# Optimization experiments

Hardware: AMD Instinct MI355X
Metric: run time of the kernel (lower is better)

## Reference

```python
import math
import jax
import jax.numpy as jnp
from jax import lax
import numpy as np

D_MODEL = 2048
BATCH = 1
SEQ = 8192
DEPTH = 4

N_MEM = 256
Q_BLOCK = 128
RMS_EPS = 1e-6
NEG_INF = -1e30
MAX_POS_OFFSET = 1024

S5_WIDTH = 1024
S5_GROUP = 16
S5_GROUPS = S5_WIDTH // S5_GROUP
S5_STATE = 64
S5_DT_MIN = 1e-3
S5_DT_MAX = 1e-1

FOX_HEADS = 8
FOX_HEAD_DIM = 128
FOX_WIDTH = FOX_HEADS * FOX_HEAD_DIM
FOX_FORGET_BIAS = 2.0

MEM_HEADS = 4
MEM_HEAD_DIM = 128
MEM_WIDTH = MEM_HEADS * MEM_HEAD_DIM

MLA_HEADS = 8
MLA_Q_RANK = 512
MLA_KV_RANK = 512
MLA_NOPE = 128
MLA_ROPE = 64
MLA_V = 128
MLA_WIDTH = MLA_HEADS * MLA_V
ROPE_THETA = 10000.0

NSA_HEADS = 8
NSA_KV_GROUPS = 2
NSA_HEAD_DIM = 128
NSA_WIDTH = NSA_HEADS * NSA_HEAD_DIM
NSA_KV = NSA_KV_GROUPS * NSA_HEAD_DIM
NSA_CMP_LEN = 32
NSA_CMP_STRIDE = 16
NSA_CMP_HIDDEN = 256
NSA_SLC_BLOCK = 64
NSA_SLC_TOPK = 16
NSA_WINDOW = 512
FORCE_SCORE = 1e6

T5_BUCKETS = 32
T5_MAX_DIST = 1024

N_EVEN = (DEPTH + 1) // 2
N_ODD = DEPTH // 2
EVEN_SPLITS = (S5_WIDTH, S5_WIDTH, FOX_WIDTH, FOX_WIDTH, FOX_WIDTH, FOX_HEADS, FOX_WIDTH, MEM_WIDTH, MEM_WIDTH)
ODD_SPLITS = (MLA_Q_RANK, MLA_KV_RANK, MLA_ROPE, MLA_WIDTH, NSA_WIDTH, NSA_KV, NSA_KV, NSA_KV, NSA_KV, NSA_KV, NSA_KV, 3 * NSA_HEADS, NSA_WIDTH, MEM_WIDTH, MEM_WIDTH)
EVEN_IN = sum(EVEN_SPLITS)
ODD_IN = sum(ODD_SPLITS)
MIX_WIDTH = S5_WIDTH + FOX_WIDTH + MEM_WIDTH


def rms_norm(x, g):
    xf = x.astype(jnp.float32)
    y = xf * lax.rsqrt(jnp.mean(xf * xf, axis=-1, keepdims=True) + RMS_EPS)
    return (y * g.astype(jnp.float32)).astype(x.dtype)


def split_cols(h, sizes):
    return jnp.split(h, np.cumsum(sizes)[:-1].tolist(), axis=-1)


def rope(x, positions):
    half = x.shape[-1] // 2
    inv_freq = ROPE_THETA ** (-jnp.arange(half, dtype=jnp.float32) / half)
    ang = positions.astype(jnp.float32)[..., None] * inv_freq
    cos = jnp.cos(ang)[:, :, None, :]
    sin = jnp.sin(ang)[:, :, None, :]
    x1 = x[..., :half].astype(jnp.float32)
    x2 = x[..., half:].astype(jnp.float32)
    return jnp.concatenate([x1 * cos - x2 * sin, x1 * sin + x2 * cos], axis=-1).astype(x.dtype)


def t5_bucket(dist):
    n = jnp.maximum(dist, 0)
    max_exact = T5_BUCKETS // 2
    log_ratio = jnp.log(jnp.maximum(n, 1).astype(jnp.float32) / max_exact) / math.log(T5_MAX_DIST / max_exact)
    large = jnp.minimum(max_exact + (log_ratio * (T5_BUCKETS - max_exact)).astype(jnp.int32), T5_BUCKETS - 1)
    return jnp.where(n < max_exact, n, large)


def causal_block_attention(q, k, v, scale, log_decay=None):
    B_, L, H, _ = q.shape
    nblk = L // Q_BLOCK
    k_idx = jnp.arange(L)
    qb = q.reshape(B_, nblk, Q_BLOCK, H, -1).swapaxes(0, 1)
    cb = None if log_decay is None else log_decay.reshape(B_, nblk, Q_BLOCK, H).swapaxes(0, 1)
    ck = None if log_decay is None else log_decay.transpose(0, 2, 1)[:, :, None, :]

    def one_block(args):
        qi, ci, blk = args
        s = jnp.einsum('bqhd,bkhd->bhqk', qi, k, preferred_element_type=jnp.float32) * scale
        if ci is not None:
            s = s + ci.transpose(0, 2, 1)[..., None] - ck
        t = blk * Q_BLOCK + jnp.arange(Q_BLOCK)
        s = jnp.where(k_idx[None, :] <= t[:, None], s, NEG_INF)
        p = jax.nn.softmax(s, axis=-1)
        return jnp.einsum('bhqk,bkhd->bqhd', p.astype(v.dtype), v)

    o = lax.map(one_block, (qb, cb, jnp.arange(nblk)))
    return o.swapaxes(0, 1).reshape(B_, L, H, v.shape[-1])


def memory_attention(q, mem_kv):
    B_, L, _ = q.shape
    M = mem_kv.shape[1]
    qh = q.reshape(B_, L, MEM_HEADS, MEM_HEAD_DIM)
    km, vm = jnp.split(mem_kv, 2, axis=-1)
    km = km.reshape(B_, M, MEM_HEADS, MEM_HEAD_DIM)
    vm = vm.reshape(B_, M, MEM_HEADS, MEM_HEAD_DIM)
    s = jnp.einsum('blhd,bmhd->bhlm', qh, km, preferred_element_type=jnp.float32) * MEM_HEAD_DIM ** -0.5
    p = jax.nn.softmax(s, axis=-1)
    return jnp.einsum('bhlm,bmhd->blhd', p.astype(vm.dtype), vm).reshape(B_, L, MEM_WIDTH)


def s5_mixer(u, lam_re, lam_im, log_dt, b_re, b_im, c_re, c_im, d_skip, w_glu):
    f32 = jnp.float32
    B_, L, _ = u.shape
    uf = u.astype(f32).reshape(B_, L, S5_GROUPS, S5_GROUP)
    dt = jnp.exp(log_dt.astype(f32))[:, None]
    lr = lam_re.astype(f32)
    li = lam_im.astype(f32)
    mag = jnp.exp(lr * dt)
    ab_re = mag * jnp.cos(li * dt)
    ab_im = mag * jnp.sin(li * dt)
    den = lr * lr + li * li
    nr = ab_re - 1.0
    f_re = (nr * lr + ab_im * li) / den
    f_im = (ab_im * lr - nr * li) / den
    br = b_re.astype(f32)
    bim = b_im.astype(f32)
    bb_re = f_re[..., None] * br - f_im[..., None] * bim
    bb_im = f_re[..., None] * bim + f_im[..., None] * br
    bu_re = jnp.einsum('gpc,blgc->blgp', bb_re, uf)
    bu_im = jnp.einsum('gpc,blgc->blgp', bb_im, uf)
    a_re = jnp.broadcast_to(ab_re, bu_re.shape)
    a_im = jnp.broadcast_to(ab_im, bu_im.shape)

    def combine(e1, e2):
        a1r, a1i, b1r, b1i = e1
        a2r, a2i, b2r, b2i = e2
        return (a2r * a1r - a2i * a1i, a2r * a1i + a2i * a1r,
                a2r * b1r - a2i * b1i + b2r, a2r * b1i + a2i * b1r + b2i)

    _, _, xr, xi = lax.associative_scan(combine, (a_re, a_im, bu_re, bu_im), axis=1)
    y = (jnp.einsum('gcp,blgp->blgc', c_re.astype(f32), xr)
         - jnp.einsum('gcp,blgp->blgc', c_im.astype(f32), xi)
         + d_skip.astype(f32) * uf).reshape(B_, L, S5_WIDTH)
    z = jax.nn.gelu(y)
    z = z * jax.nn.sigmoid(z @ w_glu.astype(f32))
    return z.astype(u.dtype)


def mla_attention(c_q, c_kv, k_rope, positions, g_cq, g_ckv, w_uq, w_ukv):
    B_, L, _ = c_q.shape
    q = (rms_norm(c_q, g_cq) @ w_uq).reshape(B_, L, MLA_HEADS, MLA_NOPE + MLA_ROPE)
    q = jnp.concatenate([q[..., :MLA_NOPE], rope(q[..., MLA_NOPE:], positions)], axis=-1)
    kv = (rms_norm(c_kv, g_ckv) @ w_ukv).reshape(B_, L, MLA_HEADS, MLA_NOPE + MLA_V)
    kr = rope(k_rope[:, :, None, :], positions)
    k = jnp.concatenate([kv[..., :MLA_NOPE], jnp.broadcast_to(kr, (B_, L, MLA_HEADS, MLA_ROPE))], axis=-1)
    v = kv[..., MLA_NOPE:]
    o = causal_block_attention(q, k, v, (MLA_NOPE + MLA_ROPE) ** -0.5)
    return o.reshape(B_, L, MLA_WIDTH)


def nsa_attention(q, k_cmp, v_cmp, k_slc, v_slc, k_win, v_win, gate_logits, positions, t5_table, cmp_pe, cmp_w1, cmp_w2):
    f32 = jnp.float32
    B_, L, _ = q.shape
    G = NSA_KV_GROUPS
    R = NSA_HEADS // NSA_KV_GROUPS
    dh = NSA_HEAD_DIM
    scale = dh ** -0.5
    nblk = L // Q_BLOCK
    qh = q.reshape(B_, L, G, R, dh)
    k_cmp, v_cmp, k_slc, v_slc, k_win, v_win = [t.reshape(B_, L, G, dh) for t in (k_cmp, v_cmp, k_slc, v_slc, k_win, v_win)]
    gates = jax.nn.sigmoid(gate_logits.astype(f32)).reshape(B_, L, G, R, 3)

    n_cmp = (L - NSA_CMP_LEN) // NSA_CMP_STRIDE + 1
    cmp_idx = np.arange(n_cmp)[:, None] * NSA_CMP_STRIDE + np.arange(NSA_CMP_LEN)[None, :]

    def compress(t, pe, w1, w2):
        blocks = t[:, cmp_idx] + pe[None, None, :, None, :]
        blocks = blocks.transpose(0, 1, 3, 2, 4).reshape(B_, n_cmp, G, NSA_CMP_LEN * dh)
        return jax.nn.gelu(blocks @ w1) @ w2

    kc = compress(k_cmp, cmp_pe[0], cmp_w1[0], cmp_w2[0])
    vc = compress(v_cmp, cmp_pe[1], cmp_w1[1], cmp_w2[1])
    cmp_end = cmp_idx[:, -1]
    cmp_end_j = jnp.asarray(cmp_end)
    pos_cmp = positions[:, cmp_end]

    n_slc = L // NSA_SLC_BLOCK
    n_top = min(NSA_SLC_TOPK, n_slc)
    cs = np.arange(n_cmp) * NSA_CMP_STRIDE
    ss = np.arange(n_slc) * NSA_SLC_BLOCK
    ov = np.clip(np.minimum(cs[:, None] + NSA_CMP_LEN, ss[None, :] + NSA_SLC_BLOCK) - np.maximum(cs[:, None], ss[None, :]), 0, None) / NSA_CMP_LEN
    overlap = jnp.asarray(ov, jnp.float32)
    k_slc_g = k_slc.transpose(0, 2, 1, 3)
    v_slc_g = v_slc.transpose(0, 2, 1, 3)

    k_win_p = jnp.pad(k_win, ((0, 0), (NSA_WINDOW, 0), (0, 0), (0, 0)))
    v_win_p = jnp.pad(v_win, ((0, 0), (NSA_WINDOW, 0), (0, 0), (0, 0)))
# ... rest of the reference not shown
```

## Files before the change

### kernel.hip

```cpp
#include <hip/hip_runtime.h>
#include <hip/hip_cooperative_groups.h>
#include <cstdio>
#include <cstdint>
namespace cg = cooperative_groups;

typedef unsigned short bf16;
typedef short bf16x8 __attribute__((ext_vector_type(8)));
typedef float f32x16 __attribute__((ext_vector_type(16)));
typedef float f32x4 __attribute__((ext_vector_type(4)));
typedef __bf16 bf2v __attribute__((ext_vector_type(2)));
typedef float f2v __attribute__((ext_vector_type(2)));

#define DI __device__ __forceinline__
#define MFMA32(a, b, c) __builtin_amdgcn_mfma_f32_32x32x16_bf16((a), (b), (c), 0, 0, 0)

#ifndef LB2
#define LB2 2
#endif
#ifndef REP_PH
#define REP_PH -1
#endif
#ifndef PHM
#define PHM 1023
#endif
#ifndef MULTI_LAUNCH
#define MULTI_LAUNCH 0
#endif

constexpr int L = 8192;
constexpr int DM = 2048;
constexpr int NPE = 7296;
constexpr int NPO = 6784;
constexpr int EVEN_IN = 7176;
constexpr int ODD_IN = 6744;
constexpr int MIXW = 2560;
constexpr float LOG2E = 1.4426950408889634f;
constexpr float NEG = -1e30f;
constexpr float EPS = 1e-6f;

constexpr size_t MB = 1024 * 1024;
constexpr size_t WS_WIN = 0;
constexpr size_t WS_WOUT = WS_WIN + 30 * MB;
constexpr size_t WS_WMEM = WS_WOUT + 10 * MB;
constexpr size_t WS_WMISC = WS_WMEM + 4 * MB;
constexpr size_t WS_XN = WS_WMISC + 10 * MB;
constexpr size_t WS_MEMN = WS_XN + 32 * MB;
constexpr size_t WS_P = WS_MEMN + 1 * MB;
constexpr size_t WS_MIXED = WS_P + 114 * MB;
constexpr size_t WS_MEMK = WS_MIXED + 40 * MB;
constexpr size_t WS_MEMVT = WS_MEMK + 256 * 1024;
constexpr size_t WS_ROPEC = WS_MEMVT + 256 * 1024;
constexpr size_t WS_ROPES = WS_ROPEC + 1 * MB;
constexpr size_t WS_FLOG = WS_ROPES + 1 * MB;
constexpr size_t WS_CUML = WS_FLOG + 1 * MB;
constexpr size_t WS_CT = WS_CUML + 256 * 1024;
constexpr size_t WS_S5P = WS_CT + 4096;
constexpr size_t WS_S5E = WS_S5P + 1 * MB;
constexpr size_t WS_CMPB = WS_S5E + 2 * MB;
constexpr size_t WS_CTR = WS_CMPB + 64 * 1024;
constexpr size_t WS_BAR = WS_CTR + 4096;
constexpr size_t WS_POSMAX = WS_BAR + 16384;
constexpr size_t WS_VAR = WS_POSMAX + 4096;
constexpr size_t WS_Z = WS_VAR;
constexpr size_t WS_VTFOX = WS_Z + 16 * MB;
constexpr size_t WS_QMLA = WS_VAR;
constexpr size_t WS_KMLA = WS_QMLA + 24 * MB;
constexpr size_t WS_VTMLA = WS_KMLA + 16 * MB;
constexpr size_t WS_VTSLC = WS_VTMLA + 16 * MB;
constexpr size_t WS_VTWIN = WS_VTSLC + 4 * MB;
constexpr size_t WS_HID = WS_VTWIN + 4 * MB;
constexpr size_t WS_KC = WS_HID + 1 * MB;
constexpr size_t WS_VCT = WS_KC + 256 * 1024;
constexpr size_t WS_NSAO = WS_VCT + 256 * 1024;
constexpr size_t WS_END = WS_NSAO + 32 * MB;
constexpr size_t WM_GLU = 0;
constexpr size_t WM_UQ = 2 * MB;
constexpr size_t WM_UKV = WM_UQ + 1536 * 512 * 2;
constexpr size_t WM_W1 = WM_UKV + 2048 * 512 * 2;
constexpr size_t WM_W2 = WM_W1 + 2 * 256 * 4096 * 2;

constexpr int SM_EXTRA = 73728;
constexpr int SM_TOTAL = 73728 + 1024;

struct Params {
  const float *x, *mem;
  const int* pos;
  const float *norm_g, *mem_norm_g, *final_norm_g, *t5, *w_out, *mem_w_kv, *even_w_in, *lam_re, *lam_im, *log_dt,
      *b_re, *b_im, *c_re, *c_im, *s5_d, *w_glu, *fox_b_f, *odd_w_in, *g_cq, *g_ckv, *w_uq, *w_ukv, *cmp_pe,
      *cmp_w1, *cmp_w2;
  float* out;
  char* ws;
};

DI unsigned pack2(float a, float b) {
  f2v v = {a, b};
  bf2v r = __builtin_convertvector(v, bf2v);
  return __builtin_bit_cast(unsigned, r);
}
DI float bflo(unsigned u) { return __uint_as_float(u << 16); }
DI float bfhi(unsigned u) { return __uint_as_float(u & 0xffff0000u); }
DI float bf2f(bf16 v) { return __uint_as_float(((unsigned)v) << 16); }
DI bf16 f2bf(float f) { return (bf16)(pack2(f, 0.f) & 0xffffu); }
DI int otid() { int z; asm volatile("s_mov_b32 %0, 0" : "=s"(z)); return (int)threadIdx.x + z; }
DI int crow(int i, int h) { return (i & 3) + 8 * (i >> 2) + 4 * h; }
DI float sigm(float x) { return 1.f / (1.f + __expf(-x)); }
DI float silu(float x) { return x * sigm(x); }
DI float gelu_t(float x) {
  float u = 0.7978845608028654f * (x + 0.044715f * x * x * x);
  float e = __expf(2.f * u);
  float t = 1.f - 2.f / (e + 1.f);
  return 0.5f * x * (1.f + t);
}
DI float ex2(float x) { return __builtin_amdgcn_exp2f(x); }
DI float wave_sum(float v) {
#pragma unroll
  for (int o = 32; o > 0; o >>= 1) v += __shfl_xor(v, o);
  return v;
}
DI uint4 pack8(const float* v) {
  uint4 u;
  u.x = pack2(v[0], v[1]); u.y = pack2(v[2], v[3]); u.z = pack2(v[4], v[5]); u.w = pack2(v[6], v[7]);
  return u;
}

struct CvtSeg {
  const float* src; int lds; int sc0; bf16* dst; int dr0; int ncols; int npad; int K; const float* kscale;
};
DI int cvt_count(const CvtSeg& s) { return (s.K >> 6) * (s.npad >> 6); }
DI void cvt_tile(const CvtSeg& s, int tile, char* smem) {
  float* T = (float*)smem;
  const int tid = otid();
  const int nkt = s.K >> 6;
  const int kt = tile % nkt, nt = tile / nkt;
  const int k0 = kt * 64, n0 = nt * 64;
  __syncthreads();
#pragma unroll
  for (int i = 0; i < 4; ++i) {
    const int k = i * 16 + (tid >> 4), n4 = (tid & 15) * 4;
    float4 v = make_float4(0.f, 0.f, 0.f, 0.f);
    if (n0 + n4 < s.ncols) {
      v = *(const float4*)(s.src + (size_t)(k0 + k) * s.lds + s.sc0 + n0 + n4);
      if (s.kscale) { float sc = s.kscale[k0 + k]; v.x *= sc; v.y *= sc; v.z *= sc; v.w *= sc; }
    }
    float* d = T + k * 65 + n4;
    d[0] = v.x; d[1] = v.y; d[2] = v.z; d[3] = v.w;
  }
  __syncthreads();
#pragma unroll
  for (int j = 0; j < 2; ++j) {
    int c = tid + 256 * j;
    int n = c >> 3, kc = (c & 7) * 8;
    float v[8];
#pragma unroll
    for (int e = 0; e < 8; ++e) v[e] = T[(kc + e) * 65 + n];
    *(uint4*)(s.dst + (size_t)(s.dr0 + n0 + n) * s.K + k0 + kc) = pack8(v);
  }
}

enum { SET_IN_EVEN = 0, SET_IN_ODD, SET_OUT, SET_MEM, SET_MISC_EVEN, SET_MISC_ODD };
DI int cvt_nseg(int set) {
  switch (set) {
    case SET_IN_EVEN: return 3;
    case SET_IN_ODD: return 5;
    case SET_OUT: return 1;
    case SET_MEM: return 1;
    case SET_MISC_EVEN: return 1;
    default: return 6;
  }
}
DI CvtSeg cvt_get(const Params& p, int set, int li, int s) {
  CvtSeg r;
  r.kscale = nullptr;
  char* ws = p.ws;
  if (set == SET_IN_EVEN) {
    r.src = p.even_w_in + (size_t)li * DM * EVEN_IN; r.lds = EVEN_IN; r.K = DM; r.dst = (bf16*)(ws + WS_WIN);
    if (s == 0) { r.sc0 = 0; r.dr0 = 0; r.ncols = 5120; r.npad = 5120; }
    else if (s == 1) { r.sc0 = 5128; r.dr0 = 5120; r.ncols = 2048; r.npad = 2048; }
    else { r.sc0 = 5120; r.dr0 = 7168; r.ncols = 8; r.npad = 128; }
  } else if (set == SET_IN_ODD) {
    r.src = p.odd_w_in + (size_t)li * DM * ODD_IN; r.lds = ODD_IN; r.K = DM; r.dst = (bf16*)(ws + WS_WIN);
    if (s == 0) { r.sc0 = 0; r.dr0 = 0; r.ncols = 1024; r.npad = 1024; }
    else if (s == 1) { r.sc0 = 1088; r.dr0 = 1024; r.ncols = 3584; r.npad = 3584; }
    else if (s == 2) { r.sc0 = 4696; r.dr0 = 4608; r.ncols = 2048; r.npad = 2048; }
    else if (s == 3) { r.sc0 = 1024; r.dr0 = 6656; r.ncols = 64; r.npad = 64; }
    else { r.sc0 = 4672; r.dr0 = 6720; r.ncols = 24; r.npad = 64; }
  } else if (set == SET_OUT) {
    r.src = p.w_out + (size_t)li * MIXW * DM; r.lds = DM; r.K = MIXW; r.dst = (bf16*)(ws + WS_WOUT);
    r.sc0 = 0; r.dr0 = 0; r.ncols = DM; r.npad = DM;
  } else if (set == SET_MEM) {
    r.src = p.mem_w_kv + (size_t)li * DM * 1024; r.lds = 1024; r.K = DM; r.dst = (bf16*)(ws + WS_WMEM);
    r.sc0 = 0; r.dr0 = 0; r.ncols = 1024; r.npad = 1024;
  } else if (set == SET_MISC_EVEN) {
    r.src = p.w_glu + (size_t)li * 1024 * 1024; r.lds = 1024; r.K = 1024; r.dst = (bf16*)(ws + WS_WMISC + WM_GLU);
    r.sc0 = 0; r.dr0 = 0; r.ncols = 1024; r.npad = 1024;
  } else {
    r.sc0 = 0; r.dr0 = 0;
    if (s == 0) {
      r.src = p.w_uq + (size_t)li * 512 * 1536; r.lds = 1536; r.K = 512; r.dst = (bf16*)(ws + WS_WMISC + WM_UQ);
      r.ncols = 1536; r.npad = 1536; r.kscale = p.g_cq + li * 512;
    } else if (s == 1) {
      r.src = p.w_ukv + (size_t)li * 512 * 2048; r.lds = 2048; r.K = 512; r.dst = (bf16*)(ws + WS_WMISC + WM_UKV);
      r.ncols = 2048; r.npad = 2048; r.kscale = p.g_ckv + li * 512;
    } else if (s < 4) {
      int which = s - 2;
      r.src = p.cmp_w1 + (size_t)(li * 2 + which) * 4096 * 256; r.lds = 256; r.K = 4096;
      r.dst = (bf16*)(ws + WS_WMISC + WM_W1) + (size_t)which * 256 * 4096; r.ncols = 256; r.npad = 256;
    } else {
      int which = s - 4;
      r.src = p.cmp_w2 + (size_t)(li * 2 + which) * 256 * 128; r.lds = 128; r.K = 256;
      r.dst = (bf16*)(ws + WS_WMISC + WM_W2) + (size_t)which * 128 * 256; r.ncols = 128; r.npad = 128;
    }
  }
  return r;
}
DI int cvt_set_count(const Params& p, int set, int li) {
  int n = 0;
  for (int s = 0; s < cvt_nseg(set); ++s) n += cvt_count(cvt_get(p, set, li, s));
  return n;
}
DI void cvt_set_task(const Params& p, int set, int li, int t, char* smem) {
  const int ns = cvt_nseg(set);
  for (int s = 0; s < ns; ++s) {
    CvtSeg sg = cvt_get(p, set, li, s);
    int c = cvt_count(sg);
    if (t < c) { cvt_tile(sg, t, smem); return; }
    t -= c;
  }
}

DI void norm_row_bf16(const float* __restrict__ src, const float* __restrict__ g, bf16* __restrict__ dst, int lane) {
  float4 v[8];
  float ss = 0.f;
#pragma unroll
  for (int i = 0; i < 8; ++i) {
    v[i] = *(const float4*)(src + (i * 64 + lane) * 4);
    ss += v[i].x * v[i].x + v[i].y * v[i].y + v[i].z * v[i].z + v[i].w * v[i].w;
  }
  ss = wave_sum(ss);
  float r = rsqrtf(ss * (1.f / DM) + EPS);
#pragma unroll
  for (int i = 0; i < 8; ++i) {
    float4 gg = *(const float4*)(g + (i * 64 + lane) * 4);
    uint2 u;
    u.x = pack2(v[i].x * r * gg.x, v[i].y * r * gg.y);
    u.y = pack2(v[i].z * r * gg.z, v[i].w * r * gg.w);
    *(uint2*)(dst + (i * 64 + lane) * 4) = u;
  }
}
DI void norm_row_f32(float* __restrict__ io, const float* __restrict__ g, int lane) {
  float4 v[8];
  float ss = 0.f;
#pragma unroll
  for (int i = 0; i < 8; ++i) {
    v[i] = *(const float4*)(io + (i * 64 + lane) * 4);
    ss += v[i].x * v[i].x + v[i].y * v[i].y + v[i].z * v[i].z + v[i].w * v[i].w;
  }
  ss = wave_sum(ss);
  float r = rsqrtf(ss * (1.f / DM) + EPS);
#pragma unroll
  for (int i = 0; i < 8; ++i) {
    float4 gg = *(const float4*)(g + (i * 64 + lane) * 4);
    float4 o;
    o.x = v[i].x * r * gg.x; o.y = v[i].y * r * gg.y; o.z = v[i].z * r * gg.z; o.w = v[i].w * r * gg.w;
    *(float4*)(io + (i * 64 + lane) * 4) = o;
  }
// ... 789 lines not shown
      }
    }
    const int nrep = (REP_PH >= 0 && ph == REP_PH) ? 2 : 1;
    for (int rep = 0; rep < nrep; ++rep) {
    if (rep) cg::this_grid().sync();
    const int tid = otid(), lane = tid & 63, w = tid >> 6, r = lane & 31, h = lane >> 5;
    const int vb = (bid & 7) * (nb >> 3) + (bid >> 3);
    int zoff_;
    asm volatile("s_mov_b32 %0, 0" : "=s"(zoff_));
    const Params& p = *(const Params*)((const char*)__builtin_amdgcn_kernarg_segment_ptr() + zoff_);
    char* ws = p.ws;
    char* const ws_ph = ws;
    bf16* XN = (bf16*)(ws + WS_XN);
    bf16* P = (bf16*)(ws + WS_P);
    bf16* MIXED = (bf16*)(ws + WS_MIXED);
    float* ROPEC = (float*)(ws + WS_ROPEC);
    float* ROPES = (float*)(ws + WS_ROPES);
    float* hbuf = p.out;
    int* CTR = (int*)(ws + WS_CTR);
    auto fetch_task = [&](int* ctr) {
      __syncthreads();
      if (tid == 0) s_task = atomicAdd(ctr, 1);
      __syncthreads();
      return s_task;
    };
    const int layer = ph == 0 ? 0 : (ph - 1) / 6;
    const int sub = ph == 0 ? -1 : (ph - 1) % 6;
    const bool even = (layer & 1) == 0;
    const int li = layer >> 1;
    const int NP = even ? NPE : NPO;

    if ((PHM & 1) && (ph == 0 || sub == 5)) {
      if (ph == 0) {
        if (bid == 0 && tid < 64) CTR[tid] = 0;
        if (bid == 1 % nb && tid < 128) {
          int mx = p.pos[tid * 64];
          for (int q = 1; q < 64; ++q) mx = max(mx, p.pos[tid * 64 + q]);
          ((int*)(ws + WS_POSMAX))[tid] = mx;
        }
        for (int i = bid * 256 + tid; i < L * 32; i += nb * 256) {
          int t = i >> 5, f = i & 31;
          float inv = powf(10000.f, -(float)f / 32.f);
          float ang = (float)p.pos[t] * inv;
          ROPEC[i] = cosf(ang);
          ROPES[i] = sinf(ang);
        }
        for (int row = bid * 4 + w; row < 256; row += nb * 4)
          norm_row_bf16(p.mem + (size_t)row * DM, p.mem_norm_g, (bf16*)(ws + WS_MEMN) + (size_t)row * DM, lane);
      }
      const int nl = ph == 0 ? 0 : layer + 1;
      if (nl < 4) {
        const float* src = ph == 0 ? p.x : hbuf;
        for (int row = bid * 4 + w; row < L; row += nb * 4)
          norm_row_bf16(src + (size_t)row * DM, p.norm_g + nl * DM, XN + (size_t)row * DM, lane);
      } else {
        for (int row = bid * 4 + w; row < L; row += nb * 4) norm_row_f32(hbuf + (size_t)row * DM, p.final_norm_g, lane);
      }
    }
    if ((PHM & 4) && sub == 0) {
      const int ntn = (NP / 128 + 1) / 2;
      const int n_in = 64 * ntn;
      const bf16* Win = (const bf16*)(ws + WS_WIN);
      for (int t = vb; t < n_in + 16; t += nb) {
        if (t < n_in) {
          int tm, tn;
          tile_map(t, ntn, tm, tn);
          const int m0 = tm * 128;
          int n0 = tn * 256;
          const int nhalf = (n0 + 128 < NP) ? 2 : 1;
          ALin af{XN + (size_t)m0 * DM, DM};
          if (even) {
            gemm_tile2(af, Win + (size_t)n0 * DM, DM, DM, smem, n0, nhalf, [&](const float* Cs) {
              if (n0 >= 4096 && n0 < 5120) {
                bf16* VT = (bf16*)(ws + WS_VTFOX);
                epi_cols(Cs, [&](int col, int r8, const float* v) {
                  *(uint4*)(VT + (size_t)(n0 - 4096 + col) * L + m0 + r8) = pack8(v);
                });
              } else if (n0 == 7168) {
                float* FL = (float*)(ws + WS_FLOG);
                for (int i = tid; i < 128 * 8; i += 256) {
                  int row = i >> 3, c = i & 7;
                  FL[(size_t)(m0 + row) * 8 + c] = Cs[row * 132 + c];
                }
              } else {
                epi_rows(Cs, [&](int row, int cc, const float* v) {
                  *(uint4*)(P + (size_t)(m0 + row) * NPE + n0 + cc) = pack8(v);
                });
              }
            });
          } else {
            gemm_tile2(af, Win + (size_t)n0 * DM, DM, DM, smem, n0, nhalf, [&](const float* Cs) {
              if (n0 == 3840 || n0 == 3968 || n0 == 4352 || n0 == 4480) {
                bf16* VT = (n0 < 4096) ? (bf16*)(ws + WS_VTSLC) + (size_t)(n0 - 3840) * L
                                       : (bf16*)(ws + WS_VTWIN) + (size_t)(n0 - 4352) * L;
                epi_cols(Cs, [&](int col, int r8, const float* v) {
                  *(uint4*)(VT + (size_t)col * L + m0 + r8) = pack8(v);
                });
              } else if (n0 == 6656) {
                epi_rope(Cs, 0, m0, ROPEC, ROPES, 1.f, [&](int row, int cl, const float* v) {
                  *(uint4*)(P + (size_t)(m0 + row) * NPO + 6656 + cl) = pack8(v);
                });
                float* GT = (float*)(ws + WS_FLOG);
                for (int i = tid; i < 128 * 24; i += 256) {
                  int row = i / 24, c = i % 24;
                  GT[(size_t)(m0 + row) * 24 + c] = Cs[row * 132 + 64 + c];
                }
              } else {
                epi_rows(Cs, [&](int row, int cc, const float* v) {
                  *(uint4*)(P + (size_t)(m0 + row) * NPO + n0 + cc) = pack8(v);
                });
              }
            });
          }
        } else {
          const int t2 = t - n_in;
          const int m0 = (t2 >> 3) * 128, n0 = (t2 & 7) * 128;
          ALin af{(const bf16*)(ws + WS_MEMN) + (size_t)m0 * DM, DM};
          gemm_tile(af, (const bf16*)(ws + WS_WMEM) + (size_t)n0 * DM, DM, DM, smem, [&](const float* Cs) {
            if (n0 < 512) {
              bf16* MK = (bf16*)(ws + WS_MEMK);
              epi_rows(Cs, [&](int row, int cc, const float* v) {
                *(uint4*)(MK + (size_t)(m0 + row) * 512 + n0 + cc) = pack8(v);
              });
            } else {
              bf16* MV = (bf16*)(ws + WS_MEMVT);
              epi_cols(Cs, [&](int col, int r8, const float* v) {
                *(uint4*)(MV + (size_t)(n0 - 512 + col) * 256 + m0 + r8) = pack8(v);
              });
            }
          });
        }
      }
    }

    auto mem_attn_task = [&](int t) {
      const int tid = otid(), lane = tid & 63, w = tid >> 6, r = lane & 31, h = lane >> 5;
      (void)tid;
      const int qt = t >> 2, head = t & 3;
      const int tq = qt * 128 + w * 32 + r;
      const int qcol = even ? 6144 : 5632, gcol = even ? 6656 : 6144;
      bf16x8 qf[8];
      load_q<128>(qf, P + (size_t)tq * NP + qcol + head * 128, h);
      f32x16 o[4];
      zero_o(o);
      float m = NEG, l = 0.f;
      CtxMem ctx{0.08838834764831845f * LOG2E};
      attn_run<128, true, true>(qf, o, m, l, (const bf16*)(ws + WS_MEMK) + head * 128, 512, nullptr, 0,
                          (const bf16*)(ws + WS_MEMVT) + (size_t)head * 128 * 256, 256, 0, ctx, smem);
      float lt = l + __shfl_xor(l, 32);
      store_out_A(o, 1.f / lt, P + (size_t)tq * NP + gcol + head * 128, MIXED + (size_t)tq * MIXW + 2048 + head * 128, h);
    };

    if ((PHM & 8) && sub == 1 && even) {
      const int cw = cvt_set_count(p, SET_OUT, layer);
      const int n_s5 = 1024, n_cum = 64, n_mem = 256;
      for (int t = bid; t < n_mem + n_s5 + n_cum + cw; t += nb) {
        if (t < n_mem) {
          mem_attn_task(t);
        } else if (t < n_mem + n_s5) {
          const int t2 = t - n_mem;
          const int ch = t2 >> 4, gq = t2 & 15;
          float* us = (float*)smem;
          __syncthreads();
          for (int i = tid; i < 128 * 8; i += 256) {
            int tt = i >> 3, c8 = (i & 7) * 8;
            uint4 u = *(const uint4*)(P + (size_t)(ch * 128 + tt) * NPE + gq * 64 + c8);
            float* d = us + tt * 64 + c8;
            d[0] = bflo(u.x); d[1] = bfhi(u.x); d[2] = bflo(u.y); d[3] = bfhi(u.y);
            d[4] = bflo(u.z); d[5] = bfhi(u.z); d[6] = bflo(u.w); d[7] = bfhi(u.w);
          }
          __syncthreads();
          const float* S5P = (const float*)(ws + WS_S5P);
          const int gp = (gq * 4 + w) * 64 + lane;
          const float ar = S5P[gp], ai = S5P[4096 + gp];
          float bbr[16], bbi[16];
#pragma unroll
          for (int c = 0; c < 16; ++c) { bbr[c] = S5P[16384 + gp * 16 + c]; bbi[c] = S5P[16384 + 65536 + gp * 16 + c]; }
          float xr = 0.f, xi = 0.f;
          for (int tt = 0; tt < 128; ++tt) {
            const float* up = us + tt * 64 + w * 16;
            float bur = 0.f, bui = 0.f;
#pragma unroll
            for (int c = 0; c < 16; ++c) { float uv = up[c]; bur += bbr[c] * uv; bui += bbi[c] * uv; }
            float nxr = ar * xr - ai * xi + bur;
            float nxi = ar * xi + ai * xr + bui;
            xr = nxr; xi = nxi;
          }
          float2* E = (float2*)(ws + WS_S5E);
          E[(size_t)ch * 4096 + gp] = make_float2(xr, xi);
        } else if (t < n_mem + n_s5 + n_cum) {
          const int ch = t - n_mem - n_s5;
          const float* FL = (const float*)(ws + WS_FLOG);
          float* CUML = (float*)(ws + WS_CUML);
          float* CT = (float*)(ws + WS_CT);
#pragma unroll
          for (int hh = 0; hh < 2; ++hh) {
            const int head = w * 2 + hh;
            const float bf = p.fox_b_f[li * 8 + head];
            const int t0 = ch * 128 + lane * 2;
            float x0 = FL[(size_t)t0 * 8 + head] + bf, x1 = FL[(size_t)(t0 + 1) * 8 + head] + bf;
            float v0 = x0 >= 0.f ? -log1pf(expf(-x0)) : x0 - log1pf(expf(x0));
            float v1 = x1 >= 0.f ? -log1pf(expf(-x1)) : x1 - log1pf(expf(x1));
            float s = v0 + v1;
            float inc = s;
#pragma unroll
            for (int o = 1; o < 64; o <<= 1) {
              float n = __shfl_up(inc, o);
// ... 69 lines not shown
            const float2* E = (const float2*)(ws + WS_S5E) + gp;
#define CSTEP(e) { float nxr = atr * xr - ati * xi + e.x; float nxi = atr * xi + ati * xr + e.y; xr = nxr; xi = nxi; }
            int c = 0;
            for (; c + 8 <= ch; c += 8) {
              float2 e0 = E[(size_t)(c + 0) * 4096], e1 = E[(size_t)(c + 1) * 4096], e2 = E[(size_t)(c + 2) * 4096],
                     e3 = E[(size_t)(c + 3) * 4096], e4 = E[(size_t)(c + 4) * 4096], e5 = E[(size_t)(c + 5) * 4096],
                     e6 = E[(size_t)(c + 6) * 4096], e7 = E[(size_t)(c + 7) * 4096];
              CSTEP(e0) CSTEP(e1) CSTEP(e2) CSTEP(e3) CSTEP(e4) CSTEP(e5) CSTEP(e6) CSTEP(e7)
            }
            for (; c < ch; ++c) {
              float2 e = E[(size_t)c * 4096];
              CSTEP(e)
            }
#undef CSTEP
          }
          float bbr[16], bbi[16];
#pragma unroll
          for (int c = 0; c < 16; ++c) { bbr[c] = S5P[16384 + gp * 16 + c]; bbi[c] = S5P[16384 + 65536 + gp * 16 + c]; }
          const int chn = lane & 15, kq = lane >> 4;
          float cb[32];
          {
            const float* cre = p.c_re + ((size_t)li * 64 + g) * 1024 + chn * 64;
            const float* cim = p.c_im + ((size_t)li * 64 + g) * 1024 + chn * 64;
#pragma unroll
            for (int ks = 0; ks < 16; ++ks) { cb[ks] = cre[4 * ks + kq]; cb[16 + ks] = -cim[4 * ks + kq]; }
          }
          const float dsk = p.s5_d[li * 1024 + g * 16 + chn];
          bf16* Z = (bf16*)(ws + WS_Z);
          for (int sc = 0; sc < 8; ++sc) {
#pragma unroll 4
            for (int tt = 0; tt < 16; ++tt) {
              const float* up = us + (sc * 16 + tt) * 64 + w * 16;
              float bur = 0.f, bui = 0.f;
#pragma unroll
              for (int c = 0; c < 16; ++c) { float uv = up[c]; bur += bbr[c] * uv; bui += bbi[c] * uv; }
              float nxr = ar * xr - ai * xi + bur;
              float nxi = ar * xi + ai * xr + bui;
              xr = nxr; xi = nxi;
              xs[tt * 132 + lane] = xr;
              xs[tt * 132 + 64 + lane] = xi;
            }
            __syncthreads();
            f32x4 y = {0.f, 0.f, 0.f, 0.f};
#pragma unroll
            for (int ks = 0; ks < 32; ++ks) {
              float a = xs[chn * 132 + 4 * ks + kq];
              y = __builtin_amdgcn_mfma_f32_16x16x4f32(a, cb[ks], y, 0, 0, 0);
            }
#pragma unroll
            for (int i = 0; i < 4; ++i) {
              int tt = 4 * kq + i;
              float uv = us[(sc * 16 + tt) * 64 + w * 16 + chn];
              float yy = y[i] + dsk * uv;
              Z[(size_t)(ch * 128 + sc * 16 + tt) * 1024 + g * 16 + chn] = f2bf(gelu_t(yy));
            }
            __syncthreads();
          }
        }
      }
    }
    if ((PHM & 32) && sub == 3 && even) {
      const bf16* Z = (const bf16*)(ws + WS_Z);
      for (int t = vb; t < 64 * 8; t += nb) {
        int tm, tn;
        tile_map(t, 8, tm, tn);
        const int m0 = tm * 128, n0 = tn * 128;
        ALin af{Z + (size_t)m0 * 1024, 1024};
        gemm_tile(af, (const bf16*)(ws + WS_WMISC + WM_GLU) + (size_t)n0 * 1024, 1024, 1024, smem, [&](const float* Cs) {
          epi_rows(Cs, [&](int row, int cc, const float* v) {
            uint4 zu = *(const uint4*)(Z + (size_t)(m0 + row) * 1024 + n0 + cc);
            uint4 gu = *(const uint4*)(P + (size_t)(m0 + row) * NPE + 1024 + n0 + cc);
            float zz[8] = {bflo(zu.x), bfhi(zu.x), bflo(zu.y), bfhi(zu.y), bflo(zu.z), bfhi(zu.z), bflo(zu.w), bfhi(zu.w)};
            float gg[8] = {bflo(gu.x), bfhi(gu.x), bflo(gu.y), bfhi(gu.y), bflo(gu.z), bfhi(gu.z), bflo(gu.w), bfhi(gu.w)};
            float o[8];
#pragma unroll
            for (int e = 0; e < 8; ++e) o[e] = zz[e] * sigm(v[e]) * silu(gg[e]);
            *(uint4*)(MIXED + (size_t)(m0 + row) * MIXW + n0 + cc) = pack8(o);
          });
        });
      }
    }
    if ((PHM & 64) && sub == 1 && !even) {
      const int cw = cvt_set_count(p, SET_OUT, layer);
      const int n_c1 = 32, n_q = 64 * 12, n_kv = 64 * 16, n_mem = 0;
      float* rsx = (float*)(smem + SM_EXTRA);
      for (int t = vb; t < n_c1 + n_q + n_kv + n_mem + cw; t += nb) {
        if (t < n_c1) {
          const int which = t >> 4, tm = (t >> 1) & 7, tn = t & 1;
          const int m0 = tm * 128, n0 = tn * 128;
          __syncthreads();
          if (tid < 128) {
            const float* CB = (const float*)(ws + WS_CMPB) + which * 16 * 256 + n0 + tid;
            float b = 0.f;
            for (int q = 0; q < 16; ++q) b += CB[q * 256];
            rsx[tid] = b;
          }
          ACmp af{P + (which ? 3328 : 3072), m0};
          bf16* HID = (bf16*)(ws + WS_HID) + (size_t)which * 1024 * 256;
          gemm_tile(af, (const bf16*)(ws + WS_WMISC + WM_W1) + (size_t)which * 256 * 4096 + (size_t)n0 * 4096, 4096, 4096,
                    smem, [&](const float* Cs) {
                      epi_rows(Cs, [&](int row, int cc, const float* v) {
                        float o[8];
#pragma unroll
                        for (int e = 0; e < 8; ++e) o[e] = gelu_t(v[e] + rsx[cc + e]);
                        *(uint4*)(HID + (size_t)(m0 + row) * 256 + n0 + cc) = pack8(o);
                      });
                    });
        } else if (t < n_c1 + n_q + n_kv) {
          const int t2 = t - n_c1;
          const bool isq = t2 < n_q;
          const int t3 = isq ? t2 : t2 - n_q;
          const int ntn = isq ? 12 : 16;
          int tm, tn;
          tile_map(t3, ntn, tm, tn);
          const int m0 = tm * 128, n0 = tn * 128;
          const bf16* Ab = P + (size_t)m0 * NPO + (isq ? 0 : 512);
          __syncthreads();
          for (int r8 = 0; r8 < 4; ++r8) {
            float ssq[8];
#pragma unroll
            for (int q = 0; q < 8; ++q) {
              int row = w * 32 + r8 * 8 + q;
              uint4 u = *(const uint4*)(Ab + (size_t)row * NPO + lane * 8);
              float a0 = bflo(u.x), a1 = bfhi(u.x), a2 = bflo(u.y), a3 = bfhi(u.y), a4 = bflo(u.z), a5 = bfhi(u.z),
                    a6 = bflo(u.w), a7 = bfhi(u.w);
              ssq[q] = a0 * a0 + a1 * a1 + a2 * a2 + a3 * a3 + a4 * a4 + a5 * a5 + a6 * a6 + a7 * a7;
            }
#pragma unroll
            for (int q = 0; q < 8; ++q) {
              float ss = wave_sum(ssq[q]);
              if (lane == 0) rsx[w * 32 + r8 * 8 + q] = rsqrtf(ss * (1.f / 512.f) + EPS);
            }
          }
          ALin af{Ab, NPO};
          if (isq) {
            bf16* QM = (bf16*)(ws + WS_QMLA);
// ... 124 lines not shown
            float lr = logf((float)n / 16.f) / 4.1588830833596715f;
            b = 16 + (int)(lr * 16.f);
            if (b > 31) b = 31;
          }
          lut[i] = p.t5[b * 8 + g * 4 + rr] * LOG2E;
        }
        for (int i = tid; i < 32 * 132; i += 256) imp[i] = 0.f;
        __syncthreads();
        const float* lutr = lut + hr * 800;
        bf16x8 qf[8];
        load_q<128>(qf, P + (size_t)tq * NPO + 2048 + head * 128, h);
        const float sc = 0.08838834764831845f * LOG2E;
        f32x16 o[4];
        float* orow = NSAO + (size_t)tq * 1024 + head * 128;

        const int ncv = min(q0 / 16 + 1, 511);
        const int last_c = (ncv - 1) >> 6;
        float m = NEG, l = 0.f;
        CtxCmp cc{tq, posq, last_c, sc, lutr, pos, 0.f, imp, ql, false};
        zero_o(o);
        const bf16* KCg = (const bf16*)(ws + WS_KC) + (size_t)g * 512 * 128;
        const bf16* VCg = (const bf16*)(ws + WS_VCT) + (size_t)g * 128 * 512;
        attn_run<128, false, false>(qf, o, m, l, KCg, 128, nullptr, 0, VCg, 512, 0, cc, smem);
        float lt = l + __shfl_xor(l, 32);
        const bool has_c = m > -1e29f;
        float m2 = has_c ? m : 0.f;
        float invl = has_c ? 1.f / lt : 0.f;
        cc.invl = invl; cc.p2 = true;
        float l2 = 0.f;
        attn_run<128, true, false>(qf, o, m2, l2, KCg, 128, nullptr, 0, VCg, 512, 0, cc, smem);
        {
          float gs = sigm(GT[(size_t)tq * 24 + head * 3 + 0]) * invl;
#pragma unroll
          for (int d = 0; d < 4; ++d)
#pragma unroll
            for (int i4 = 0; i4 < 4; ++i4) {
              int dv0 = d * 32 + 8 * i4 + 4 * h;
              float4 v = make_float4(o[d][4 * i4] * gs, o[d][4 * i4 + 1] * gs, o[d][4 * i4 + 2] * gs, o[d][4 * i4 + 3] * gs);
              *(float4*)(orow + dv0) = v;
            }
        }
        __syncthreads();
        for (int q8 = 0; q8 < 8; ++q8) {
          const int qq = w * 8 + q8;
          const int tt = q0 + qq;
          const int cur = tt >> 6;
          const float* ip = imp + qq * 132;
          const int j0 = lane, j1 = lane + 64;
          const bool v0 = j0 <= cur, v1 = j1 <= cur;
          const bool f0 = (j0 == 0) || (j0 == cur) || (j0 == cur - 1);
          const bool f1 = (j1 == cur) || (j1 == cur - 1);
          const int nforced = cur == 0 ? 1 : (cur == 1 ? 2 : 3);
          const int nfree = 16 - nforced;
          const float a0 = ip[j0], a1 = ip[j1];
          int r0 = 0, r1 = 0;
          for (int jj = 0; jj <= cur; ++jj) {
            bool fj = (jj == 0) || (jj == cur) || (jj == cur - 1);
            if (fj) continue;
            float vj = ip[jj];
            r0 += (vj > a0 || (vj == a0 && jj < j0)) ? 1 : 0;
            r1 += (vj > a1 || (vj == a1 && jj < j1)) ? 1 : 0;
          }
          bool s0 = v0 && (f0 || r0 < nfree);
          bool s1 = v1 && (f1 || r1 < nfree);
          unsigned long long b0 = __ballot(s0), b1 = __ballot(s1);
          if (lane == 0) {
            sel[qq * 4 + 0] = (unsigned)b0; sel[qq * 4 + 1] = (unsigned)(b0 >> 32);
            sel[qq * 4 + 2] = (unsigned)b1; sel[qq * 4 + 3] = (unsigned)(b1 >> 32);
          }
        }
        __syncthreads();
        unsigned un0, un1, un2, un3;
        {
          un0 = sel[r * 4 + 0]; un1 = sel[r * 4 + 1]; un2 = sel[r * 4 + 2]; un3 = sel[r * 4 + 3];
#pragma unroll
          for (int of = 1; of < 32; of <<= 1) {
            un0 |= __shfl_xor(un0, of); un1 |= __shfl_xor(un1, of); un2 |= __shfl_xor(un2, of); un3 |= __shfl_xor(un3, of);
          }
          un0 = __builtin_amdgcn_readfirstlane(un0); un1 = __builtin_amdgcn_readfirstlane(un1);
          un2 = __builtin_amdgcn_readfirstlane(un2); un3 = __builtin_amdgcn_readfirstlane(un3);
        }
        {
          const unsigned long long ulo = (unsigned long long)un0 | ((unsigned long long)un1 << 32);
          const unsigned long long uhi = (unsigned long long)un2 | ((unsigned long long)un3 << 32);
          const unsigned long long mlo = (unsigned long long)sel[ql * 4] | ((unsigned long long)sel[ql * 4 + 1] << 32);
          const unsigned long long mhi = (unsigned long long)sel[ql * 4 + 2] | ((unsigned long long)sel[ql * 4 + 3] << 32);
          int pqmin = pos[q0];
          for (int q = 1; q < 32; ++q) pqmin = min(pqmin, pos[q0 + q]);
          const int* posmax = (const int*)(ws + WS_POSMAX);
          zero_o(o);
          m = NEG; l = 0.f;
          {
            CtxSlc cs{tq, posq, sc, lutr, pos, ulo, uhi, mlo, mhi, posmax, pqmin, q0};
            attn_run<128, true, false>(qf, o, m, l, P + 3584 + g * 128, NPO, nullptr, 0,
                                       (const bf16*)(ws + WS_VTSLC) + (size_t)g * 128 * L, L, cs.next(-1), cs, smem);
          }
          {
            CtxSlcFar cf{sc, lutr[799], ulo, uhi, mlo, mhi, posmax, pqmin, q0};
            attn_run<128, true, false>(qf, o, m, l, P + 3584 + g * 128, NPO, nullptr, 0,
                                       (const bf16*)(ws + WS_VTSLC) + (size_t)g * 128 * L, L, cf.next(-1), cf, smem);
          }
          lt = l + __shfl_xor(l, 32);
          float gs = sigm(GT[(size_t)tq * 24 + head * 3 + 1]) / lt;
#pragma unroll
          for (int d = 0; d < 4; ++d)
#pragma unroll
            for (int i4 = 0; i4 < 4; ++i4) {
              int dv0 = d * 32 + 8 * i4 + 4 * h;
              float4 v = *(float4*)(orow + dv0);
              v.x += o[d][4 * i4] * gs; v.y += o[d][4 * i4 + 1] * gs; v.z += o[d][4 * i4 + 2] * gs; v.w += o[d][4 * i4 + 3] * gs;
              *(float4*)(orow + dv0) = v;
            }
        }
        {
          const int kfirst = q0 - 511 > 0 ? (q0 - 511) >> 6 : 0;
          CtxWin cwn{tq, posq, (q0 + 31) >> 6, sc, lutr, pos};
          zero_o(o);
// ... 104 lines not shown
```

Baseline: 5.277 ms.

## Pad activation strides, move out-weight conversion earlier, use radix-select for NSA top-k

Pads the row strides of the normalized input, the converted input-projection weights and the S5 Z buffer (2048 to 2112, 1024 to 1088), likely so GEMM loads avoid LDS or cache bank conflicts. Moves conversion of the output-projection weights out of the later mixer phases into a separate task loop in sub-phase 0, so that work is spread differently across blocks. Replaces the O(n) per-lane rank counting in NSA top-k block selection with a bitwise radix threshold search using wave ballots, with ties broken by lane order. Workspace offsets grow to fit the padded buffers.

```diff
diff --git a/kernel.hip b/kernel.hip
--- a/kernel.hip
+++ b/kernel.hip
@@ -34,17 +34,19 @@
 constexpr int EVEN_IN = 7176;
 constexpr int ODD_IN = 6744;
 constexpr int MIXW = 2560;
+constexpr int LDX = 2112;
+constexpr int LDZ = 1088;
 constexpr float LOG2E = 1.4426950408889634f;
 constexpr float NEG = -1e30f;
 constexpr float EPS = 1e-6f;
 
 constexpr size_t MB = 1024 * 1024;
 constexpr size_t WS_WIN = 0;
-constexpr size_t WS_WOUT = WS_WIN + 30 * MB;
+constexpr size_t WS_WOUT = WS_WIN + 32 * MB;
 constexpr size_t WS_WMEM = WS_WOUT + 10 * MB;
 constexpr size_t WS_WMISC = WS_WMEM + 4 * MB;
-constexpr size_t WS_XN = WS_WMISC + 10 * MB;
-constexpr size_t WS_MEMN = WS_XN + 32 * MB;
+constexpr size_t WS_XN = WS_WMISC + 11 * MB;
+constexpr size_t WS_MEMN = WS_XN + 36 * MB;
 constexpr size_t WS_P = WS_MEMN + 1 * MB;
 constexpr size_t WS_MIXED = WS_P + 114 * MB;
 constexpr size_t WS_MEMK = WS_MIXED + 40 * MB;
@@ -62,7 +64,7 @@
 constexpr size_t WS_POSMAX = WS_BAR + 16384;
 constexpr size_t WS_VAR = WS_POSMAX + 4096;
 constexpr size_t WS_Z = WS_VAR;
-constexpr size_t WS_VTFOX = WS_Z + 16 * MB;
+constexpr size_t WS_VTFOX = WS_Z + 18 * MB;
 constexpr size_t WS_QMLA = WS_VAR;
 constexpr size_t WS_KMLA = WS_QMLA + 24 * MB;
 constexpr size_t WS_VTMLA = WS_KMLA + 16 * MB;
@@ -74,7 +76,7 @@
 constexpr size_t WS_NSAO = WS_VCT + 256 * 1024;
 constexpr size_t WS_END = WS_NSAO + 32 * MB;
 constexpr size_t WM_GLU = 0;
-constexpr size_t WM_UQ = 2 * MB;
+constexpr size_t WM_UQ = 5 * MB / 2;
 constexpr size_t WM_UKV = WM_UQ + 1536 * 512 * 2;
 constexpr size_t WM_W1 = WM_UKV + 2048 * 512 * 2;
 constexpr size_t WM_W2 = WM_W1 + 2 * 256 * 4096 * 2;
@@ -124,7 +126,7 @@
 }
 
 struct CvtSeg {
-  const float* src; int lds; int sc0; bf16* dst; int dr0; int ncols; int npad; int K; const float* kscale;
+  const float* src; int lds; int sc0; bf16* dst; int dr0; int ncols; int npad; int K; const float* kscale; int ldd;
 };
 DI int cvt_count(const CvtSeg& s) { return (s.K >> 6) * (s.npad >> 6); }
 DI void cvt_tile(const CvtSeg& s, int tile, char* smem) {
@@ -153,7 +155,7 @@
     float v[8];
 #pragma unroll
     for (int e = 0; e < 8; ++e) v[e] = T[(kc + e) * 65 + n];
-    *(uint4*)(s.dst + (size_t)(s.dr0 + n0 + n) * s.K + k0 + kc) = pack8(v);
+    *(uint4*)(s.dst + (size_t)(s.dr0 + n0 + n) * s.ldd + k0 + kc) = pack8(v);
   }
 }
 
@@ -211,6 +213,7 @@
       r.dst = (bf16*)(ws + WS_WMISC + WM_W2) + (size_t)which * 128 * 256; r.ncols = 128; r.npad = 128;
     }
   }
+  r.ldd = (set == SET_IN_EVEN || set == SET_IN_ODD) ? LDX : (set == SET_MISC_EVEN ? LDZ : r.K);
   return r;
 }
 DI int cvt_set_count(const Params& p, int set, int li) {
@@ -1106,7 +1109,7 @@
       if (nl < 4) {
         const float* src = ph == 0 ? p.x : hbuf;
         for (int row = bid * 4 + w; row < L; row += nb * 4)
-          norm_row_bf16(src + (size_t)row * DM, p.norm_g + nl * DM, XN + (size_t)row * DM, lane);
+          norm_row_bf16(src + (size_t)row * DM, p.norm_g + nl * DM, XN + (size_t)row * LDX, lane);
       } else {
         for (int row = bid * 4 + w; row < L; row += nb * 4) norm_row_f32(hbuf + (size_t)row * DM, p.final_norm_g, lane);
       }
@@ -1122,9 +1125,9 @@
           const int m0 = tm * 128;
           int n0 = tn * 256;
           const int nhalf = (n0 + 128 < NP) ? 2 : 1;
-          ALin af{XN + (size_t)m0 * DM, DM};
+          ALin af{XN + (size_t)m0 * LDX, LDX};
           if (even) {
-            gemm_tile2(af, Win + (size_t)n0 * DM, DM, DM, smem, n0, nhalf, [&](const float* Cs) {
+            gemm_tile2(af, Win + (size_t)n0 * LDX, LDX, DM, smem, n0, nhalf, [&](const float* Cs) {
               if (n0 >= 4096 && n0 < 5120) {
                 bf16* VT = (bf16*)(ws + WS_VTFOX);
                 epi_cols(Cs, [&](int col, int r8, const float* v) {
@@ -1143,7 +1146,7 @@
               }
             });
           } else {
-            gemm_tile2(af, Win + (size_t)n0 * DM, DM, DM, smem, n0, nhalf, [&](const float* Cs) {
+            gemm_tile2(af, Win + (size_t)n0 * LDX, LDX, DM, smem, n0, nhalf, [&](const float* Cs) {
               if (n0 == 3840 || n0 == 3968 || n0 == 4352 || n0 == 4480) {
                 bf16* VT = (n0 < 4096) ? (bf16*)(ws + WS_VTSLC) + (size_t)(n0 - 3840) * L
                                        : (bf16*)(ws + WS_VTWIN) + (size_t)(n0 - 4352) * L;
@@ -1187,6 +1190,17 @@
       }
     }
 
+    if ((PHM & 4) && sub == 0) {
+      const int cw = cvt_set_count(p, SET_OUT, layer), cw4 = (cw + 3) >> 2;
+      for (;;) {
+        const int t = fetch_task(CTR + 32 + ph);
+        if (t >= cw4) break;
+        for (int q = 0; q < 4; ++q) {
+          const int ci = t * 4 + q;
+          if (ci < cw) cvt_set_task(p, SET_OUT, layer, ci, smem);
+        }
+      }
+    }
     auto mem_attn_task = [&](int t) {
       const int tid = otid(), lane = tid & 63, w = tid >> 6, r = lane & 31, h = lane >> 5;
       (void)tid;
@@ -1206,7 +1220,7 @@
     };
 
     if ((PHM & 8) && sub == 1 && even) {
-      const int cw = cvt_set_count(p, SET_OUT, layer);
+      const int cw = 0;
       const int n_s5 = 1024, n_cum = 64, n_mem = 256;
       for (int t = bid; t < n_mem + n_s5 + n_cum + cw; t += nb) {
         if (t < n_mem) {
@@ -1382,7 +1396,7 @@
               int tt = 4 * kq + i;
               float uv = us[(sc * 16 + tt) * 64 + w * 16 + chn];
               float yy = y[i] + dsk * uv;
-              Z[(size_t)(ch * 128 + sc * 16 + tt) * 1024 + g * 16 + chn] = f2bf(gelu_t(yy));
+              Z[(size_t)(ch * 128 + sc * 16 + tt) * LDZ + g * 16 + chn] = f2bf(gelu_t(yy));
             }
             __syncthreads();
           }
@@ -1395,10 +1409,10 @@
         int tm, tn;
         tile_map(t, 8, tm, tn);
         const int m0 = tm * 128, n0 = tn * 128;
-        ALin af{Z + (size_t)m0 * 1024, 1024};
-        gemm_tile(af, (const bf16*)(ws + WS_WMISC + WM_GLU) + (size_t)n0 * 1024, 1024, 1024, smem, [&](const float* Cs) {
+        ALin af{Z + (size_t)m0 * LDZ, LDZ};
+        gemm_tile(af, (const bf16*)(ws + WS_WMISC + WM_GLU) + (size_t)n0 * LDZ, LDZ, 1024, smem, [&](const float* Cs) {
           epi_rows(Cs, [&](int row, int cc, const float* v) {
-            uint4 zu = *(const uint4*)(Z + (size_t)(m0 + row) * 1024 + n0 + cc);
+            uint4 zu = *(const uint4*)(Z + (size_t)(m0 + row) * LDZ + n0 + cc);
             uint4 gu = *(const uint4*)(P + (size_t)(m0 + row) * NPE + 1024 + n0 + cc);
             float zz[8] = {bflo(zu.x), bfhi(zu.x), bflo(zu.y), bfhi(zu.y), bflo(zu.z), bfhi(zu.z), bflo(zu.w), bfhi(zu.w)};
             float gg[8] = {bflo(gu.x), bfhi(gu.x), bflo(gu.y), bfhi(gu.y), bflo(gu.z), bfhi(gu.z), bflo(gu.w), bfhi(gu.w)};
@@ -1411,7 +1425,7 @@
       }
     }
     if ((PHM & 64) && sub == 1 && !even) {
-      const int cw = cvt_set_count(p, SET_OUT, layer);
+      const int cw = 0;
       const int n_c1 = 32, n_q = 64 * 12, n_kv = 64 * 16, n_mem = 0;
       float* rsx = (float*)(smem + SM_EXTRA);
       for (int t = vb; t < n_c1 + n_q + n_kv + n_mem + cw; t += nb) {
@@ -1642,17 +1656,29 @@
           const bool f1 = (j1 == cur) || (j1 == cur - 1);
           const int nforced = cur == 0 ? 1 : (cur == 1 ? 2 : 3);
           const int nfree = 16 - nforced;
-          const float a0 = ip[j0], a1 = ip[j1];
-          int r0 = 0, r1 = 0;
-          for (int jj = 0; jj <= cur; ++jj) {
-            bool fj = (jj == 0) || (jj == cur) || (jj == cur - 1);
-            if (fj) continue;
-            float vj = ip[jj];
-            r0 += (vj > a0 || (vj == a0 && jj < j0)) ? 1 : 0;
-            r1 += (vj > a1 || (vj == a1 && jj < j1)) ? 1 : 0;
-          }
-          bool s0 = v0 && (f0 || r0 < nfree);
-          bool s1 = v1 && (f1 || r1 < nfree);
+          const bool c0 = v0 && !f0, c1 = v1 && !f1;
+          const unsigned u0 = __float_as_uint(ip[j0]), u1 = __float_as_uint(ip[j1]);
+          const int ncand = __popcll(__ballot(c0)) + __popcll(__ballot(c1));
+          bool s0, s1;
+          if (ncand <= nfree) {
+            s0 = v0; s1 = v1;
+          } else {
+            unsigned T = 0u;
+            for (int bit = 30; bit >= 0; --bit) {
+              const unsigned cth = T | (1u << bit);
+              const int cnt = __popcll(__ballot(c0 && u0 >= cth)) + __popcll(__ballot(c1 && u1 >= cth));
+              if (cnt >= nfree) T = cth;
+            }
+            const bool g0 = c0 && u0 > T, g1 = c1 && u1 > T;
+            const bool e0 = c0 && u0 == T, e1 = c1 && u1 == T;
+            const unsigned long long me0 = __ballot(e0), me1 = __ballot(e1);
+            const int need0 = nfree - (__popcll(__ballot(g0)) + __popcll(__ballot(g1)));
+            const int need1 = need0 - __popcll(me0);
+            const int rk0 = __builtin_amdgcn_mbcnt_hi((unsigned)(me0 >> 32), __builtin_amdgcn_mbcnt_lo((unsigned)me0, 0u));
+            const int rk1 = __builtin_amdgcn_mbcnt_hi((unsigned)(me1 >> 32), __builtin_amdgcn_mbcnt_lo((unsigned)me1, 0u));
+            s0 = (v0 && f0) || g0 || (e0 && rk0 < need0);
+            s1 = (v1 && f1) || g1 || (e1 && rk1 < need1);
+          }
           unsigned long long b0 = __ballot(s0), b1 = __ballot(s1);
           if (lane == 0) {
             sel[qq * 4 + 0] = (unsigned)b0; sel[qq * 4 + 1] = (unsigned)(b0 >> 32);
```

Result: faster. 5.127 ms (-2.9%).
